# Performance work log

Measured on AMD Instinct MI355X. Metric: run time of the kernel, lower is better.

Reference implementation:

```python
import jax
import jax.numpy as jnp
from jax import lax

D_MODEL = 1024
BATCH = 16
SEQ = 256
DEPTH = 4
DEC_BATCH = 2
DEC_SEQ = 1024
PAST_LEN = 512

GRID_W = 64
N_AB = (DEPTH + 1) // 2
N_C = DEPTH // 2
D_FF = 4 * D_MODEL
EPS = 1e-6
ROPE_BASE = 10000.0
Q_BLOCK = 128
H_A = 4
DK_A = D_MODEL // 16
DV_A = D_MODEL // 8
GK_RANK = 16
GATE_NORM = 16.0
GLA_CHUNK = 64
H_B = 8
KV_B = 2
G_B = H_B // KV_B
D_B = 64
WINDOW = 128
WIN_BLOCK = 128
AB_SPLITS = (H_A * DK_A, H_A * DK_A, H_A * DV_A, H_A * DV_A, 2 * GK_RANK, H_B * D_B, KV_B * D_B, KV_B * D_B)
AB_IN = 2 * H_A * DK_A + 2 * H_A * DV_A + 2 * GK_RANK + H_B * D_B + 2 * KV_B * D_B
MIX_AB = H_A * DV_A + H_B * D_B
H_C = 16
NOPE_C = 64
ROPE_C = 32
V_C = 64
Q_LORA = 384
KV_LORA = 256
DOWN_C = Q_LORA + KV_LORA + ROPE_C


def rmsnorm(x, g):
    xf = x.astype(jnp.float32)
    y = xf * lax.rsqrt(jnp.mean(xf * xf, axis=-1, keepdims=True) + EPS)
    return (y * g.astype(jnp.float32)).astype(x.dtype)


def split_last(x, sizes):
    out, o = [], 0
    for s in sizes:
        out.append(x[..., o:o + s])
        o += s
    return out


def rope_2d(x, rows, cols):
    hd = x.shape[-1]
    nf = hd // 4
    inv = ROPE_BASE ** (-jnp.arange(nf, dtype=jnp.float32) / nf)
    ang = jnp.stack([rows[:, None] * inv, cols[:, None] * inv], axis=1)
    ang = ang.reshape((ang.shape[0],) + (1,) * (x.ndim - 3) + (2, nf))
    cos, sin = jnp.cos(ang), jnp.sin(ang)
    xr = x.astype(jnp.float32).reshape(x.shape[:-1] + (2, 2, nf))
    x1, x2 = xr[..., 0, :], xr[..., 1, :]
    out = jnp.stack([x1 * cos - x2 * sin, x1 * sin + x2 * cos], axis=-2)
    return out.reshape(x.shape).astype(x.dtype)


def adaln(cvec, w_mod, b_mod):
    m = jax.nn.silu(cvec) @ w_mod + b_mod
    m = m.reshape(cvec.shape[0], 1, 6, D_MODEL)
    return [m[:, :, i] for i in range(6)]


def pre(x, g, shift, scale):
    return rmsnorm(x, g) * (1 + scale) + shift


def post(x, out, g, gate):
    return x + gate * rmsnorm(out, g)


def sq_relu_mlp(h, w1, w2):
    return jnp.square(jax.nn.relu(h @ w1)) @ w2


def gla_chunked(q, k, v, g, s0):
    B, L, H, _ = q.shape
    dv = v.shape[-1]
    nc = L // GLA_CHUNK

    def chunks(a):
        return a.astype(jnp.float32).reshape(B, nc, GLA_CHUNK, H, a.shape[-1]).transpose(1, 0, 3, 2, 4)

    causal = jnp.tril(jnp.ones((GLA_CHUNK, GLA_CHUNK), dtype=bool))

    def step(s, inp):
        qc, kc, vc, gc = inp
        b = jnp.cumsum(gc, axis=2)
        o_inter = jnp.einsum('bhtd,bhde->bhte', qc * jnp.exp(b), s)
        diff = b[:, :, :, None, :] - b[:, :, None, :, :]
        decay = jnp.exp(jnp.where(causal[:, :, None], diff, -jnp.inf))
        att = jnp.einsum('bhtsd,bhsd->bhts', qc[:, :, :, None, :] * decay, kc)
        o_intra = jnp.einsum('bhts,bhse->bhte', att, vc)
        b_last = b[:, :, -1:, :]
        s_new = jnp.exp(b_last[:, :, 0, :])[..., None] * s + jnp.einsum('bhsd,bhse->bhde', kc * jnp.exp(b_last - b), vc)
        return s_new, o_inter + o_intra

    s_fin, o = lax.scan(step, s0.astype(jnp.float32), (chunks(q), chunks(k), chunks(v), chunks(g)))
    o = o.transpose(1, 0, 3, 2, 4).reshape(B, L, H, dv)
    return o, s_fin


def dense_attn(q, k, v, scale, sink=None):
    B, Lq, KV, G, d = q.shape
    nb = Lq // Q_BLOCK
    qb = q.reshape(B, nb, Q_BLOCK, KV, G, d).transpose(1, 0, 2, 3, 4, 5)

    def block(qblk):
        s = jnp.einsum('bqkgd,bskd->bkgqs', qblk, k).astype(jnp.float32) * scale
        if sink is not None:
            sk = jnp.broadcast_to(sink.astype(jnp.float32).reshape(1, KV, G, 1, 1), s.shape[:-1] + (1,))
            p = jax.nn.softmax(jnp.concatenate([sk, s], axis=-1), axis=-1)[..., 1:]
        else:
            p = jax.nn.softmax(s, axis=-1)
        return jnp.einsum('bkgqs,bskd->bqkgd', p.astype(v.dtype), v)

    o = lax.map(block, qb)
    return o.transpose(1, 0, 2, 3, 4, 5).reshape(B, Lq, KV, G, v.shape[-1])


def banded_attn(q, k, v, k_ctx, v_ctx, scale, sink):
    B, L, KV, G, d = q.shape
    W = WIN_BLOCK
    nb = L // W
    Lc = k_ctx.shape[1]
    qb = q.reshape(B, nb, W, KV, G, d)

    def band(a):
        ap = jnp.pad(a, ((0, 0), (W, W), (0, 0), (0, 0))).reshape(B, nb + 2, W, KV, a.shape[-1])
        return jnp.concatenate([ap[:, :-2], ap[:, 1:-1], ap[:, 2:]], axis=2)

    kb, vb = band(k), band(v)
    qi = jnp.arange(L).reshape(nb, W)
    ki = jnp.arange(nb)[:, None] * W - W + jnp.arange(3 * W)[None, :]
    mask = (ki[:, None, :] >= 0) & (ki[:, None, :] < L) & (jnp.abs(qi[:, :, None] - ki[:, None, :]) <= WINDOW)
    s_loc = jnp.einsum('bnqkgd,bnskd->bnkgqs', qb, kb).astype(jnp.float32) * scale
    s_loc = jnp.where(mask[None, :, None, None], s_loc, -jnp.inf)
    s_ctx = jnp.einsum('bnqkgd,bckd->bnkgqc', qb, k_ctx).astype(jnp.float32) * scale
    s_sink = jnp.broadcast_to(sink.astype(jnp.float32).reshape(1, 1, KV, G, 1, 1), s_ctx.shape[:-1] + (1,))
    p = jax.nn.softmax(jnp.concatenate([s_sink, s_ctx, s_loc], axis=-1), axis=-1)
    p_ctx = p[..., 1:1 + Lc].astype(v.dtype)
    p_loc = p[..., 1 + Lc:].astype(v.dtype)
    o = jnp.einsum('bnkgqc,bckd->bnqkgd', p_ctx, v_ctx) + jnp.einsum('bnkgqs,bnskd->bnqkgd', p_loc, vb)
    return o.reshape(B, L, KV, G, v.shape[-1])


def mixer_ab(h, w_in, w_gk_f, b_gk_f, w_gk_b, b_gk_b, g_gla, sink, w_out, ctx=None, pos=None):
    B, L, _ = h.shape
    q_a, k_a, v_a, g_a, gk_lo, q_b, k_b, v_b = split_last(h @ w_in, AB_SPLITS)
    q_a = q_a.reshape(B, L, H_A, DK_A) * (DK_A ** -0.5)
    k_a = k_a.reshape(B, L, H_A, DK_A)
    v_a = v_a.reshape(B, L, H_A, DV_A)

    def log_decay(lo, w, b):
        return (jax.nn.log_sigmoid((lo @ w + b).astype(jnp.float32)) / GATE_NORM).reshape(B, L, H_A, DK_A)

    ld_f = log_decay(gk_lo[..., :GK_RANK], w_gk_f, b_gk_f)
    ld_b = log_decay(gk_lo[..., GK_RANK:], w_gk_b, b_gk_b)
    if ctx is None:
        s0_f = jnp.zeros((B, H_A, DK_A, DV_A), jnp.float32)
        s0_b = jnp.zeros((B, H_A, DK_A, DV_A), jnp.float32)
    else:
        s0_f, s0_b, k_ctx, v_ctx = ctx
    rev = lambda a: jnp.flip(a, axis=1)
    o_fwd, s_fwd = gla_chunked(q_a, k_a, v_a, ld_f, s0_f)
    o_bwd, s_bwd = gla_chunked(rev(q_a), rev(k_a), rev(v_a), rev(ld_b), s0_b)
    o_gla = (o_fwd + rev(o_bwd)).astype(h.dtype)
    o_gla = rmsnorm(o_gla, g_gla) * jax.nn.silu(g_a.reshape(B, L, H_A, DV_A))

    q_b = q_b.reshape(B, L, H_B, D_B)
    k_b = k_b.reshape(B, L, KV_B, D_B)
    v_b = v_b.reshape(B, L, KV_B, D_B)
    scale = D_B ** -0.5
    sink_g = sink.reshape(KV_B, G_B)
    if ctx is None:
        o_swa = dense_attn(q_b.reshape(B, L, KV_B, G_B, D_B), k_b, v_b, scale, sink_g)
        new = (s_fwd.astype(h.dtype), s_bwd.astype(h.dtype), k_b, v_b)
    else:
        rows, cols = pos
        q_b = rope_2d(q_b, rows, cols)
        k_b = rope_2d(k_b, rows, cols)
        o_swa = banded_attn(q_b.reshape(B, L, KV_B, G_B, D_B), k_b, v_b, k_ctx, v_ctx, scale, sink_g)
        new = None
    out = jnp.concatenate([o_gla.reshape(B, L, H_A * DV_A), o_swa.reshape(B, L, H_B * D_B)], axis=-1) @ w_out
    return out, new


def mla_expand(c_kv, k_rope, w_ukv):
    B, L, _ = c_kv.shape
    kv = (c_kv @ w_ukv).reshape(B, L, H_C, NOPE_C + V_C)
    k = jnp.concatenate([kv[..., :NOPE_C], jnp.broadcast_to(k_rope[:, :, None, :], (B, L, H_C, ROPE_C))], axis=-1)
    return k, kv[..., NOPE_C:]


def mixer_c(h, w_down, g_q, g_kv, w_uq, w_ukv, w_o, ctx=None, pos=None):
    B, L, _ = h.shape
    c_q, c_kv, k_rope = split_last(h @ w_down, (Q_LORA, KV_LORA, ROPE_C))
    q = (rmsnorm(c_q, g_q) @ w_uq).reshape(B, L, H_C, NOPE_C + ROPE_C)
    c_kv = rmsnorm(c_kv, g_kv)
    if ctx is None:
        k, v = mla_expand(c_kv, k_rope, w_ukv)
        new = (c_kv, k_rope)
    else:
        rows, cols = pos
        q = jnp.concatenate([q[..., :NOPE_C], rope_2d(q[..., NOPE_C:], rows, cols)], axis=-1)
        k, v = mla_expand(c_kv, rope_2d(k_rope, rows, cols), w_ukv)
        ckv_ctx, kr_ctx = ctx
        k_c, v_c = mla_expand(ckv_ctx, kr_ctx, w_ukv)
        k = jnp.concatenate([k_c, k], axis=1)
        v = jnp.concatenate([v_c, v], axis=1)
        new = None
    o = dense_attn(q[:, :, :, None, :], k, v, (NOPE_C + ROPE_C) ** -0.5)
    return o.reshape(B, L, H_C * V_C) @ w_o, new


def setup_inputs(seed: int = 0) -> dict:
    key = jax.random.key(seed)
    ks = jax.random.split(key, 32)

    def nrm(k, shape, scale):
        return jax.random.normal(k, shape, jnp.float32) * scale

    return {
        'x_prompt': nrm(ks[0], (BATCH, SEQ, D_MODEL), 1.0),
        'x_sample': nrm(ks[1], (DEC_BATCH, DEC_SEQ, D_MODEL), 1.0),
        'state_gla_fwd': nrm(ks[2], (DEC_BATCH, N_AB, H_A, DK_A, DV_A), 0.5),
        'state_gla_bwd': nrm(ks[3], (DEC_BATCH, N_AB, H_A, DK_A, DV_A), 0.5),
        'cache_swa_k': nrm(ks[4], (DEC_BATCH, N_AB, PAST_LEN, KV_B, D_B), 1.0),
        'cache_swa_v': nrm(ks[5], (DEC_BATCH, N_AB, PAST_LEN, KV_B, D_B), 1.0),
        'cache_mla_ckv': nrm(ks[6], (DEC_BATCH, N_C, PAST_LEN, KV_LORA), 1.0),
        'cache_mla_kr': nrm(ks[7], (DEC_BATCH, N_C, PAST_LEN, ROPE_C), 1.0),
        'c': nrm(ks[8], (DEC_BATCH, D_MODEL), 1.0),
        'c_ctx': nrm(ks[9], (D_MODEL,), 1.0),
        'w_mod': nrm(ks[10], (DEPTH, D_MODEL, 6 * D_MODEL), 0.5 * D_MODEL ** -0.5),
        'b_mod': nrm(ks[11], (DEPTH, 6 * D_MODEL), 0.02),
        'g_norm': 1.0 + nrm(ks[12], (DEPTH, 4, D_MODEL), 0.05),
        'w_ff1': nrm(ks[13], (DEPTH, D_MODEL, D_FF), D_MODEL ** -0.5),
        'w_ff2': nrm(ks[14], (DEPTH, D_FF, D_MODEL), D_FF ** -0.5),
        'w_in_ab': nrm(ks[15], (N_AB, D_MODEL, AB_IN), D_MODEL ** -0.5),
        'w_gk_f': nrm(ks[16], (N_AB, GK_RANK, H_A * DK_A), GK_RANK ** -0.5),
# ... rest of the reference not shown
```

## Files before the change

### kernel.hip

```cpp
#include <hip/hip_runtime.h>
#include <hip/hip_cooperative_groups.h>
#include <cstdio>
#include <cstdint>
namespace cg = cooperative_groups;

#ifndef MK_ONE_LAUNCH
#define MK_ONE_LAUNCH 1
#endif

#define LAS __attribute__((address_space(3)))
#define GAS __attribute__((address_space(1)))
typedef unsigned short bf16_t;
typedef short bf16x8 __attribute__((ext_vector_type(8)));
typedef float f32x4 __attribute__((ext_vector_type(4)));
typedef float f32x2 __attribute__((ext_vector_type(2)));
typedef unsigned u32x4 __attribute__((ext_vector_type(4)));
typedef unsigned u32x2 __attribute__((ext_vector_type(2)));

constexpr int D = 1024, TP = 4096, TS = 2048, T = TP + TS, FF = 4096;
constexpr int NPROJ = 2336, NPROJ_PAD = 2560, NDOWN = 672, NDOWN_PAD = 768;
constexpr int C_QA = 0, C_KA = 256, C_VA = 512, C_GA = 1024, C_LO = 1536, C_QB = 1568, C_KB = 2080, C_VB = 2208;
constexpr float EPS = 1e-6f;
constexpr int NTHREADS = 512, NWAVES = 8;
constexpr int LDS_BYTES = 147456;
// ... 108 lines not shown
                    u32x4 w; w.x = cvt_pk_bf16(v0[0], v0[1]); w.y = cvt_pk_bf16(v0[2], v0[3]); w.z = cvt_pk_bf16(v1[0], v1[1]); w.w = cvt_pk_bf16(v1[2], v1[3]);
                    *(u32x4*)(rowp + bj * HALF) = w; } }
    }
};
struct EpiF32 {
    static constexpr bool PERM = true;
    float* O; int ldc; int npn; size_t split_stride;
    __device__ __forceinline__ void operator()(const f32x4 (&acc)[2][2][4][2], const Unit& u, int wr, int wc, int fr, int fq) const {
        const int s = u.pn / npn, pn = u.pn - s * npn;
        float* base = O + (size_t)s * split_stride;
        const int row0 = u.pm * BM + wr * 64 + fr, col0 = pn * BM + wc * 32 + 8 * fq;
#pragma unroll
        for (int ai = 0; ai < 2; ++ai)
#pragma unroll
            for (int m = 0; m < 4; ++m) { __builtin_amdgcn_sched_barrier(0); float* rowp = base + (size_t)(row0 + ai * HALF + m * 16) * ldc + col0;
#pragma unroll
                for (int bj = 0; bj < 2; ++bj) { *(f32x4*)(rowp + bj * HALF) = acc[ai][bj][m][0]; *(f32x4*)(rowp + bj * HALF + 4) = acc[ai][bj][m][1]; } }
    }
};

template <class Epi, class Sched>
__device__ __forceinline__ void gemm_phase(LAS unsigned char* lds, const Gemm g, const Sched& S, const Epi& E, const int tid) {
    const int wid = __builtin_amdgcn_readfirstlane(tid >> 6), lane = tid & 63, wr = wid >> 2, wc = wid & 3, fr = lane & 15, fq = lane >> 4;
    const int K = g.K, nt = K / BK;
    unsigned voffA[2], voffB[2];
#pragma unroll
    for (int i = 0; i < 2; ++i) { int R, C; stage_rc(tid * 16 + i * 8192, R, C); const int Rb = Epi::PERM ? ((R & ~31) + perm32(R & 31)) : R;
        voffA[i] = (unsigned)(R * g.lda + C) * 2u; voffB[i] = (unsigned)(Rb * g.ldb + C) * 2u; }
    const size_t kstep = (size_t)(BK * 2);
    const size_t hstepA = (size_t)HALF * g.lda * 2, hstepB = (size_t)HALF * g.ldb * 2;
    const size_t tstepA = 2 * hstepA, tstepB = 2 * hstepB;
    const unsigned ldsw = (unsigned)wid * 1024u;
    const int aoff = lds_byte(wr * 64 + fr, fq * 8), boff = lds_byte(wc * 32 + fr, fq * 8);
#define PG8_SA(b, h) (((b) * 2 + (h)) * HTB)
#define PG8_SB(b, h) ((4 + (b) * 2 + (h)) * HTB)
#define PG8_STAGE(bufoff, gbase, voff) do { _Pragma("unroll") for (int _i = 0; _i < 2; ++_i) \
        __builtin_amdgcn_global_load_lds((const unsigned*)((const char*)(gbase) + (voff)[_i]), (LAS unsigned*)(lds + (bufoff) + ldsw + _i * 8192), 16, 0, 0); } while (0)
#define PG8_LDA(dst, b, h) do { _Pragma("unroll") for (int m = 0; m < 4; ++m) _Pragma("unroll") for (int k = 0; k < 2; ++k) dst[m][k] = *(const LAS bf16x8*)(lds + PG8_SA(b, h) + aoff + m * 2048 + k * 1024); } while (0)
#define PG8_LDB(dst, b, h) do { _Pragma("unroll") for (int n = 0; n < 2; ++n) _Pragma("unroll") for (int k = 0; k < 2; ++k) dst[n][k] = *(const LAS bf16x8*)(lds + PG8_SB(b, h) + boff + n * 2048 + k * 1024); } while (0)
#define PG8_MMA(ai, bj, At, Bt) do { __builtin_amdgcn_s_setprio(1); _Pragma("unroll") for (int m = 0; m < 4; ++m) _Pragma("unroll") for (int n = 0; n < 2; ++n) _Pragma("unroll") for (int k = 0; k < 2; ++k) \
        acc[ai][bj][m][n] = __builtin_amdgcn_mfma_f32_16x16x32_bf16(Bt[n][k], At[m][k], acc[ai][bj][m][n], 0, 0, 0); __builtin_amdgcn_s_setprio(0); } while (0)
#define PG8_WAIT_V(n) asm volatile("s_waitcnt vmcnt(" #n ")" ::: "memory")
#define PG8_WAIT_L(n) asm volatile("s_waitcnt lgkmcnt(" #n ")" ::: "memory")
#define PG8_BAR __builtin_amdgcn_s_barrier()
#define PG8_SCHED __builtin_amdgcn_sched_barrier(0)
#define PG8_UA(u) ((const char*)g.A + (size_t)(u).pm * tstepA + (size_t)((u).pn / g.npn) * (size_t)g.a_split * 2)
#define PG8_UB(u) ((const char*)g.Bt + (size_t)(u).pn * tstepB)
    Unit cur, nxt; int ui = 0;
    if (!S.next(0, cur)) return;
    f32x4 acc[2][2][4][2];
#pragma unroll
    for (int a = 0; a < 2; ++a)
#pragma unroll
        for (int b = 0; b < 2; ++b)
#pragma unroll
            for (int m = 0; m < 4; ++m)
#pragma unroll
                for (int n = 0; n < 2; ++n) acc[a][b][m][n] = (f32x4){0.f, 0.f, 0.f, 0.f};
    bf16x8 At[4][2], B0[2][2], B1[2][2];
    const char* cA = PG8_UA(cur); const char* cB = PG8_UB(cur);
    PG8_STAGE(PG8_SB(0, 0), cB, voffB); PG8_STAGE(PG8_SB(0, 1), cB + hstepB, voffB); PG8_STAGE(PG8_SA(0, 0), cA, voffA); PG8_STAGE(PG8_SA(0, 1), cA + hstepA, voffA);
    if (wr == 1) PG8_BAR;
    PG8_WAIT_V(2); PG8_BAR;
    PG8_STAGE(PG8_SB(1, 0), cB + kstep, voffB); PG8_STAGE(PG8_SA(1, 0), cA + kstep, voffA); PG8_STAGE(PG8_SB(1, 1), cB + hstepB + kstep, voffB);
    PG8_WAIT_V(6); PG8_BAR;
    for (;;) {
        const bool has_next = S.next(ui + 1, nxt);
        const char* nA = has_next ? PG8_UA(nxt) : cA; const char* nB = has_next ? PG8_UB(nxt) : cB;
        for (int t = 0; t < nt; t += 2) {
            const bool last = (t == nt - 2);
            const char* a1 = cA + (size_t)(t + 1) * kstep;
            const char* a2 = last ? nA : cA + (size_t)(t + 2) * kstep; const char* b2 = last ? nB : cB + (size_t)(t + 2) * kstep;
            const char* a3 = a2 + kstep; const char* b3 = b2 + kstep;
            PG8_LDB(B0, 0, 0); PG8_LDB(B1, 0, 1); PG8_SCHED; PG8_LDA(At, 0, 0); PG8_STAGE(PG8_SA(1, 1), a1 + hstepA, voffA);
            PG8_WAIT_V(8); PG8_WAIT_L(0); PG8_BAR; PG8_MMA(0, 0, At, B0); PG8_MMA(0, 1, At, B1); PG8_BAR; PG8_SCHED;
            PG8_LDA(At, 0, 1); PG8_STAGE(PG8_SB(0, 0), b2, voffB); PG8_STAGE(PG8_SB(0, 1), b2 + hstepB, voffB); PG8_STAGE(PG8_SA(0, 0), a2, voffA);
            PG8_WAIT_V(8); PG8_WAIT_L(0); PG8_BAR; PG8_MMA(1, 0, At, B0); PG8_MMA(1, 1, At, B1); PG8_BAR; PG8_SCHED;
            PG8_LDB(B0, 1, 0); PG8_LDB(B1, 1, 1); PG8_SCHED; PG8_LDA(At, 1, 0); PG8_STAGE(PG8_SA(0, 1), a2 + hstepA, voffA);
            PG8_WAIT_V(8); PG8_WAIT_L(0); PG8_BAR; PG8_MMA(0, 0, At, B0); PG8_MMA(0, 1, At, B1); PG8_BAR; PG8_SCHED;
            PG8_LDA(At, 1, 1); PG8_STAGE(PG8_SB(1, 0), b3, voffB); PG8_STAGE(PG8_SB(1, 1), b3 + hstepB, voffB); PG8_STAGE(PG8_SA(1, 0), a3, voffA);
            PG8_WAIT_V(8); PG8_WAIT_L(0); PG8_BAR; PG8_MMA(1, 0, At, B0); PG8_MMA(1, 1, At, B1); PG8_BAR; PG8_SCHED;
        }
        if (wr == 0) PG8_BAR;
        E(acc, cur, wr, wc, fr, fq);
        if (!has_next) break;
#pragma unroll
        for (int a = 0; a < 2; ++a)
#pragma unroll
            for (int b = 0; b < 2; ++b)
#pragma unroll
                for (int m = 0; m < 4; ++m)
#pragma unroll
                    for (int n = 0; n < 2; ++n) acc[a][b][m][n] = (f32x4){0.f, 0.f, 0.f, 0.f};
        cur = nxt; cA = nA; cB = nB; ++ui;
        if (wr == 1) PG8_BAR;
    }
    PG8_WAIT_V(0);
    PG8_BAR;
#undef PG8_SA
#undef PG8_SB
#undef PG8_STAGE
#undef PG8_LDA
#undef PG8_LDB
#undef PG8_MMA
#undef PG8_WAIT_V
#undef PG8_WAIT_L
#undef PG8_BAR
#undef PG8_SCHED
#undef PG8_UA
#undef PG8_UB
}
}

struct Args { const float* in[29]; float* out; unsigned char* ws; int ph_lo, ph_hi; };
struct Ctx { unsigned char* ws; float* out; int z, tid, bid, G; };

#define MFMA16(a, b, c) __builtin_amdgcn_mfma_f32_16x16x32_bf16((a), (b), (c), 0, 0, 0)

__device__ __forceinline__ void transpose_load(const float* W, int N, int item, int lane, float (&wv)[32]) {
    const int nblk = N / 32, kb = item / nblk, nb = item % nblk, k0 = 64 * kb, n0 = 32 * nb;
#pragma unroll
    for (int i = 0; i < 32; ++i) { const int kk = 2 * i + (lane >> 5); wv[i] = W[(size_t)(k0 + kk) * N + n0 + (lane & 31)]; }
}
__device__ __forceinline__ void transpose_finish(int N, bf16_t* WT, int npad, int ksub, LAS float* scr, int item, int lane, const float (&wv)[32]) {
    const int nblk = N / 32, kb = item / nblk, nb = item % nblk, k0 = 64 * kb, n0 = 32 * nb;
#pragma unroll
    for (int i = 0; i < 32; ++i) { const int kk = 2 * i + (lane >> 5); scr[kk * 33 + (lane & 31)] = wv[i]; }
    asm volatile("s_waitcnt lgkmcnt(0)" ::: "memory");
    const int c = lane & 7;
    const int ks = k0 / ksub, kin = k0 - ks * ksub;
    bf16_t* dbase = WT + (size_t)ks * npad * ksub + kin + 8 * c;
#pragma unroll
    for (int j = 0; j < 4; ++j) { const int n = (lane >> 3) + 8 * j; const LAS float* s = scr + (8 * c) * 33 + n;
        u32x4 o; o.x = pk2(s[0 * 33], s[1 * 33]); o.y = pk2(s[2 * 33], s[3 * 33]); o.z = pk2(s[4 * 33], s[5 * 33]); o.w = pk2(s[6 * 33], s[7 * 33]);
        *(u32x4*)(dbase + (size_t)(n0 + n) * ksub) = o; }
    asm volatile("s_waitcnt lgkmcnt(0)" ::: "memory");
}

struct MatDesc { const float* W; bf16_t* WT; int K, N, npad, ksub, items; };
__device__ __forceinline__ MatDesc get_mat(const Args& a, const Ctx& cx, int mi) {
    MatDesc m; unsigned char* ws = cx.ws;
    if (mi < 4)       { m.W = (a.in[13] + cx.z) + (size_t)mi * D * FF; m.WT = (bf16_t*)(ws + WS_WFF1) + (size_t)mi * FF * D; m.K = D; m.N = FF; m.npad = FF; m.ksub = D; }
    else if (mi < 8)  { const int l = mi - 4; m.W = (a.in[14] + cx.z) + (size_t)l * FF * D; m.WT = (bf16_t*)(ws + WS_WFF2) + (size_t)l * FF * D; m.K = FF; m.N = D; m.npad = D; m.ksub = FF / 2; }
    else if (mi < 10) { const int i = mi - 8; m.W = (a.in[15] + cx.z) + (size_t)i * D * NPROJ; m.WT = (bf16_t*)(ws + WS_WIN) + (size_t)i * NPROJ_PAD * D; m.K = D; m.N = NPROJ; m.npad = NPROJ_PAD; m.ksub = D; }
    else if (mi < 12) { const int i = mi - 10; m.W = (a.in[22] + cx.z) + (size_t)i * D * D; m.WT = (bf16_t*)(ws + WS_WOUT) + (size_t)i * D * D; m.K = D; m.N = D; m.npad = D; m.ksub = D / 2; }
    else if (mi < 14) { const int i = mi - 12; m.W = (a.in[23] + cx.z) + (size_t)i * D * NDOWN; m.WT = (bf16_t*)(ws + WS_WDOWN) + (size_t)i * NDOWN_PAD * D; m.K = D; m.N = NDOWN; m.npad = NDOWN_PAD; m.ksub = D / 2; }
    else if (mi < 16) { const int i = mi - 14; m.W = (a.in[26] + cx.z) + (size_t)i * 384 * 1536; m.WT = (bf16_t*)(ws + WS_WUQ) + (size_t)i * 1536 * 384; m.K = 384; m.N = 1536; m.npad = 1536; m.ksub = 384; }
    else if (mi < 18) { const int i = mi - 16; m.W = (a.in[27] + cx.z) + (size_t)i * 256 * 2048; m.WT = (bf16_t*)(ws + WS_WUKV) + (size_t)i * 2048 * 256; m.K = 256; m.N = 2048; m.npad = 2048; m.ksub = 256; }
    else              { const int i = mi - 18; m.W = (a.in[28] + cx.z) + (size_t)i * D * D; m.WT = (bf16_t*)(ws + WS_WO) + (size_t)i * D * D; m.K = D; m.N = D; m.npad = D; m.ksub = D / 2; }
    m.items = (m.K / 64) * (m.N / 32);
    return m;
}

__device__ __forceinline__ void prologue(const Args& a, const Ctx& cx, LAS unsigned char* lds) {
    const int tid = cx.tid, lane = tid & 63, wave = tid >> 6, G = cx.G, bid = cx.bid;
    unsigned char* ws = cx.ws;
    {
        LAS float* sc = (LAS float*)lds;
        LAS float* red = (LAS float*)(lds + 12288);
        for (int i = tid; i < 3 * D; i += NTHREADS) { const int g = i >> 10, k = i & 1023; const float v = (g == 0) ? (a.in[9] + cx.z)[k] : (a.in[8] + cx.z)[(g - 1) * D + k]; sc[i] = silu_f(v); }
        __syncthreads();
        float* MOD = (float*)(ws + WS_MOD);
        for (int it = bid; it < 4 * 48; it += G) {
            const int l = it / 48, jb = it % 48, jq = tid & 31, kg = tid >> 5, j = jb * 128 + jq * 4;
            const float* wp = (a.in[10] + cx.z) + ((size_t)l * D + kg * 64) * 6144 + j;
            f32x4 a0 = {0.f, 0.f, 0.f, 0.f}, a1 = a0, a2 = a0;
#pragma unroll 32
            for (int k = 0; k < 64; ++k) { const f32x4 w = *(const f32x4*)(wp + (size_t)k * 6144); const int kk = kg * 64 + k;
                a0 += w * sc[kk]; a1 += w * sc[D + kk]; a2 += w * sc[2 * D + kk]; }
#pragma unroll
            for (int e = 0; e < 4; ++e) { red[(kg * 3 + 0) * 128 + jq * 4 + e] = a0[e]; red[(kg * 3 + 1) * 128 + jq * 4 + e] = a1[e]; red[(kg * 3 + 2) * 128 + jq * 4 + e] = a2[e]; }
            __syncthreads();
            if (tid < 384) { const int g = tid >> 7, jj = tid & 127; float s = 0.f;
#pragma unroll
                for (int q = 0; q < 16; ++q) s += red[(q * 3 + g) * 128 + jj];
                MOD[((size_t)l * 3 + g) * 6144 + jb * 128 + jj] = s + (a.in[11] + cx.z)[(size_t)l * 6144 + jb * 128 + jj]; }
            __syncthreads();
        }
    }
    __syncthreads();
    {
        LAS float* scr = (LAS float*)(lds + wave * 16384);
        const int gw = bid * NWAVES + wave, NGW = G * NWAVES;
        int mi = 0, base = 0;
        MatDesc m = get_mat(a, cx, 0);
        int g = gw;
        while (mi < 20 && g - base >= m.items) { base += m.items; ++mi; if (mi < 20) m = get_mat(a, cx, mi); }
        float wv[32];
        if (mi < 20) transpose_load(m.W, m.N, g - base, lane, wv);
        while (mi < 20) {
            const MatDesc mc = m; const int itc = g - base;
            g += NGW;
            while (mi < 20 && g - base >= m.items) { base += m.items; ++mi; if (mi < 20) m = get_mat(a, cx, mi); }
            float wn[32];
            if (mi < 20) transpose_load(m.W, m.N, g - base, lane, wn);
            transpose_finish(mc.N, mc.WT, mc.npad, mc.ksub, scr, itc, lane, wv);
#pragma unroll
            for (int i = 0; i < 32; ++i) wv[i] = wn[i];
        }
    }
    {
        const size_t gt = (size_t)bid * NTHREADS + tid, NGT = (size_t)G * NTHREADS;
        for (int i = 0; i < 2; ++i) {
            u32x4* z1 = (u32x4*)((bf16_t*)(ws + WS_WIN) + (size_t)i * NPROJ_PAD * D + (size_t)NPROJ * D);
            for (size_t x = gt; x < (size_t)(NPROJ_PAD - NPROJ) * D / 8; x += NGT) z1[x] = (u32x4){0u, 0u, 0u, 0u};
            for (int ks = 0; ks < 2; ++ks) {
                u32x4* z2 = (u32x4*)((bf16_t*)(ws + WS_WDOWN) + (size_t)i * NDOWN_PAD * D + (size_t)ks * NDOWN_PAD * (D / 2) + (size_t)NDOWN * (D / 2));
                for (size_t x = gt; x < (size_t)(NDOWN_PAD - NDOWN) * (D / 2) / 8; x += NGT) z2[x] = (u32x4){0u, 0u, 0u, 0u}; }
        }
        f32x2* tab64 = (f32x2*)(ws + WS_TAB); f32x2* tab32 = tab64 + 64 * 16;
        for (size_t x = gt; x < 64 * 16; x += NGT) { const int pos = (int)x >> 4, f = (int)x & 15; const float inv = powf(10000.f, -(float)f / 16.f); const float ang = (float)pos * inv; tab64[x] = (f32x2){cosf(ang), sinf(ang)}; }
        for (size_t x = gt; x < 64 * 8; x += NGT) { const int pos = (int)x >> 3, f = (int)x & 7; const float inv = powf(10000.f, -(float)f / 8.f); const float ang = (float)pos * inv; tab32[x] = (f32x2){cosf(ang), sinf(ang)}; }
        bf16_t* csk = (bf16_t*)(ws + WS_CSK); bf16_t* csv = (bf16_t*)(ws + WS_CSV);
        for (size_t x = gt; x < (size_t)2 * 2 * 512 * 128 / 4; x += NGT) {
            const size_t e = x * 4; const int b = (int)(e / (2 * 65536)), i = (int)(e / 65536) & 1; const size_t r = e % 65536;
            const size_t d = ((size_t)(i * 2 + b)) * 65536 + r;
            const f32x4 k = *(const f32x4*)((a.in[4] + cx.z) + e), v = *(const f32x4*)((a.in[5] + cx.z) + e);
            *(u32x2*)(csk + d) = (u32x2){pk2(k[0], k[1]), pk2(k[2], k[3])};
            *(u32x2*)(csv + d) = (u32x2){pk2(v[0], v[1]), pk2(v[2], v[3])};
        }
    }
}

__device__ __forceinline__ int mod_group(int r) { return r < TP ? 0 : 1 + ((r - TP) >> 10); }

__device__ __forceinline__ void pre_rows(const Args& a, const Ctx& cx, int l) {
    constexpr int RB = 3;
    const int lane = cx.tid & 63, gw = cx.bid * NWAVES + (cx.tid >> 6), NGW = cx.G * NWAVES;
    const float* MOD = (const float*)(cx.ws + WS_MOD) + (size_t)l * 3 * 6144;
    const float* gA = (a.in[12] + cx.z) + (size_t)l * 4 * D;
    bf16_t* H = (bf16_t*)(cx.ws + WS_H);
    for (int rb = gw * RB; rb < T; rb += NGW * RB) {
        f32x4 v[RB][4], vg[4]; float s[RB];
#pragma unroll
        for (int j = 0; j < 4; ++j) vg[j] = *(const f32x4*)(gA + lane * 4 + 256 * j);
#pragma unroll
        for (int q = 0; q < RB; ++q) { const int r = (rb + q < T) ? rb + q : T - 1;
            const float* xr = (r < TP) ? (a.in[0] + cx.z) + (size_t)r * D : (a.in[1] + cx.z) + (size_t)(r - TP) * D;
            float t = 0.f;
#pragma unroll
            for (int j = 0; j < 4; ++j) { v[q][j] = *(const f32x4*)(xr + lane * 4 + 256 * j); t += v[q][j][0] * v[q][j][0] + v[q][j][1] * v[q][j][1] + v[q][j][2] * v[q][j][2] + v[q][j][3] * v[q][j][3]; }
            s[q] = t; }
#pragma unroll
        for (int off = 1; off < 64; off <<= 1) {
#pragma unroll
            for (int q = 0; q < RB; ++q) s[q] += __shfl_xor(s[q], off); }
#pragma unroll
        for (int q = 0; q < RB; ++q) { const int r = rb + q; if (r >= T) continue;
            const float rstd = rsqrtf(s[q] * (1.f / D) + EPS);
            const float* m = MOD + (size_t)mod_group(r) * 6144;
#pragma unroll
            for (int j = 0; j < 4; ++j) { const int c = lane * 4 + 256 * j;
                const f32x4 sh = *(const f32x4*)(m + c), scl = *(const f32x4*)(m + D + c);
                const f32x4 h = v[q][j] * rstd * vg[j] * (scl + 1.f) + sh;
                *(u32x2*)(H + (size_t)r * D + c) = (u32x2){pk2(h[0], h[1]), pk2(h[2], h[3])}; } }
    }
}

__device__ __forceinline__ void post_rows(const Args& a, const Ctx& cx, bool x_from_input, const float* gate_base  , const float* gB,
                                          bool has_next, const float* gC, const float* shift_base, const float* scale_base, bool dry) {
    constexpr int RB = 3;
    const int lane = cx.tid & 63, gw = cx.bid * NWAVES + (cx.tid >> 6), NGW = cx.G * NWAVES;
    const bf16_t* OUT = (const bf16_t*)(cx.ws + WS_OUT);
    bf16_t* H = dry ? (bf16_t*)(cx.ws + WS_U + 24 * MiB) : (bf16_t*)(cx.ws + WS_H);
    float* xout = dry ? (float*)(cx.ws + WS_U) : cx.out;
    for (int rb = gw * RB; rb < T; rb += NGW * RB) {
        f32x4 o[RB][4], x[RB][4]; float s[RB], s2[RB]; size_t mg[RB];
        const size_t mg0 = (size_t)mod_group(rb < T ? rb : T - 1) * 6144;
        f32x4 vgB[4], vgt[4];
#pragma unroll
        for (int j = 0; j < 4; ++j) { const int c = lane * 4 + 256 * j; vgB[j] = *(const f32x4*)(gB + c); vgt[j] = *(const f32x4*)(gate_base + mg0 + c); }
#pragma unroll
        for (int q = 0; q < RB; ++q) { const int r = (rb + q < T) ? rb + q : T - 1;
            const float* xr = x_from_input ? ((r < TP) ? (a.in[0] + cx.z) + (size_t)r * D : (a.in[1] + cx.z) + (size_t)(r - TP) * D) : cx.out + (size_t)r * D;
            mg[q] = (size_t)mod_group(r) * 6144;
#pragma unroll
            for (int j = 0; j < 4; ++j) { const int c = lane * 4 + 256 * j;
                { const u32x2 p0 = *(const u32x2*)(OUT + (size_t)r * D + c), p1 = *(const u32x2*)(OUT + OUT_SPLIT + (size_t)r * D + c);
                  o[q][j] = (f32x4){bflo(p0.x) + bflo(p1.x), bfhi(p0.x) + bfhi(p1.x), bflo(p0.y) + bflo(p1.y), bfhi(p0.y) + bfhi(p1.y)}; }
                x[q][j] = *(const f32x4*)(xr + c); } }
#pragma unroll
        for (int q = 0; q < RB; ++q) { float t = 0.f;
#pragma unroll
            for (int j = 0; j < 4; ++j) t += o[q][j][0] * o[q][j][0] + o[q][j][1] * o[q][j][1] + o[q][j][2] * o[q][j][2] + o[q][j][3] * o[q][j][3];
            s[q] = t; }
#pragma unroll
        for (int off = 1; off < 64; off <<= 1) {
#pragma unroll
            for (int q = 0; q < RB; ++q) s[q] += __shfl_xor(s[q], off); }
#pragma unroll
        for (int q = 0; q < RB; ++q) { const int r = rb + q; const float rstd = rsqrtf(s[q] * (1.f / D) + EPS); float t = 0.f;
            const bool same = (mg[q] == mg0);
#pragma unroll
            for (int j = 0; j < 4; ++j) { const int c = lane * 4 + 256 * j;
                const f32x4 gt = same ? vgt[j] : *(const f32x4*)(gate_base + mg[q] + c);
                x[q][j] = x[q][j] + gt * (o[q][j] * rstd * vgB[j]);
                if (r < T) *(f32x4*)(xout + (size_t)r * D + c) = x[q][j];
                t += x[q][j][0] * x[q][j][0] + x[q][j][1] * x[q][j][1] + x[q][j][2] * x[q][j][2] + x[q][j][3] * x[q][j][3]; }
            s2[q] = t; }
        if (has_next) {
            f32x4 vgC[4], vsh[4], vsc[4];
#pragma unroll
            for (int j = 0; j < 4; ++j) { const int c = lane * 4 + 256 * j; vgC[j] = *(const f32x4*)(gC + c); vsh[j] = *(const f32x4*)(shift_base + mg0 + c); vsc[j] = *(const f32x4*)(scale_base + mg0 + c); }
#pragma unroll
            for (int off = 1; off < 64; off <<= 1) {
#pragma unroll
                for (int q = 0; q < RB; ++q) s2[q] += __shfl_xor(s2[q], off); }
#pragma unroll
            for (int q = 0; q < RB; ++q) { const int r = rb + q; const float rstd2 = rsqrtf(s2[q] * (1.f / D) + EPS);
                const bool same = (mg[q] == mg0);
#pragma unroll
                for (int j = 0; j < 4; ++j) { const int c = lane * 4 + 256 * j;
                    const f32x4 sh = same ? vsh[j] : *(const f32x4*)(shift_base + mg[q] + c), scl = same ? vsc[j] : *(const f32x4*)(scale_base + mg[q] + c);
                    const f32x4 h = x[q][j] * rstd2 * vgC[j] * (scl + 1.f) + sh;
                    if (r < T) *(u32x2*)(H + (size_t)r * D + c) = (u32x2){pk2(h[0], h[1]), pk2(h[2], h[3])}; } }
        }
    }
}

__device__ __forceinline__ void mla_mid(const Args& a, const Ctx& cx, int i) {
    constexpr int RB = 3;
    const int lane = cx.tid & 63, gw = cx.bid * NWAVES + (cx.tid >> 6), NGW = cx.G * NWAVES;
    const float* DOWN = (const float*)(cx.ws + WS_OUT);
    bf16_t* CQ = (bf16_t*)(cx.ws + WS_CQ); bf16_t* CKV = (bf16_t*)(cx.ws + WS_CKV); bf16_t* KR = (bf16_t*)(cx.ws + WS_KR);
    const float* gq = (a.in[24] + cx.z) + (size_t)i * 384; const float* gkv = (a.in[25] + cx.z) + (size_t)i * 256;
    const f32x2* tab32 = (const f32x2*)(cx.ws + WS_TAB) + 64 * 16;
    for (int r = T + gw; r < T + 1024; r += NGW) {
        const int rr = r - T, b = rr >> 9, j = rr & 511;
        const float* src = (a.in[6] + cx.z) + ((size_t)((b * 2 + i) * 512 + j)) * 256;
        float v[4];
#pragma unroll
        for (int q = 0; q < 4; ++q) v[q] = src[lane + 64 * q];
        const float kr = (lane < 32) ? (a.in[7] + cx.z)[((size_t)((b * 2 + i) * 512 + j)) * 32 + lane] : 0.f;
#pragma unroll
        for (int q = 0; q < 4; ++q) CKV[(size_t)r * 256 + lane + 64 * q] = (bf16_t)f2bf(v[q]);
        if (lane < 32) KR[(size_t)r * 32 + lane] = (bf16_t)f2bf(kr);
    }
    for (int rb = gw * RB; rb < T; rb += NGW * RB) {
        float q[RB][6], kv[RB][4], kr[RB], ot[RB], sq[RB], sk[RB], vq[6], vk[4];
#pragma unroll
        for (int j = 0; j < 6; ++j) vq[j] = gq[lane + 64 * j];
#pragma unroll
        for (int j = 0; j < 4; ++j) vk[j] = gkv[lane + 64 * j];
#pragma unroll
        for (int u = 0; u < RB; ++u) { const int r = (rb + u < T) ? rb + u : T - 1; const float* dr = DOWN + (size_t)r * NDOWN_PAD;
#pragma unroll
            for (int j = 0; j < 6; ++j) q[u][j] = dr[lane + 64 * j] + dr[DOWN_SPLIT + lane + 64 * j];
#pragma unroll
            for (int j = 0; j < 4; ++j) kv[u][j] = dr[384 + lane + 64 * j] + dr[DOWN_SPLIT + 384 + lane + 64 * j];
            kr[u] = dr[640 + (lane & 31)] + dr[DOWN_SPLIT + 640 + (lane & 31)];
            ot[u] = dr[640 + ((lane & 31) ^ 8)] + dr[DOWN_SPLIT + 640 + ((lane & 31) ^ 8)]; }
#pragma unroll
        for (int u = 0; u < RB; ++u) { float s = 0.f, t = 0.f;
#pragma unroll
// ... 382 lines not shown
    gla_vt_store(lds, tid, vpre);
    __syncthreads();
    {
        const int dir = w >> 2, tt = w & 3;
        const LAS bf16_t* Qm = (const LAS bf16_t*)(lds + (dir ? GL_QB : GL_QF)); const LAS bf16_t* Km = (const LAS bf16_t*)(lds + (dir ? GL_KB : GL_KF));
        LAS bf16_t* AT = (LAS bf16_t*)(lds + (dir ? GL_AB : GL_AF));
        bf16x8 af[2];
#pragma unroll
        for (int ks = 0; ks < 2; ++ks) af[ks] = *(const LAS bf16x8*)(Qm + (tt * 16 + fr) * 72 + ks * 32 + fq * 8);
#pragma unroll
        for (int st = 0; st < 4; ++st) { f32x4 acc = {0.f, 0.f, 0.f, 0.f};
#pragma unroll
            for (int ks = 0; ks < 2; ++ks) { const bf16x8 bfv = *(const LAS bf16x8*)(Km + (st * 16 + fr) * 72 + ks * 32 + fq * 8); acc = MFMA16(af[ks], bfv, acc); }
#pragma unroll
            for (int j = 0; j < 4; ++j) { const int t = tt * 16 + fq * 4 + j, s = st * 16 + fr; const bool keep = dir ? (s >= t) : (s <= t);
                AT[t * 72 + s] = (bf16_t)f2bf(keep ? acc[j] : 0.f); } }
    }
    __syncthreads();
    {
        const int tt = w & 3, eg = w >> 2;
        LAS float* OS = (LAS float*)(lds + GL_G);
        const LAS bf16_t* VT = (const LAS bf16_t*)(lds + GL_VT);
        bf16x8 a1[2], a2[2], a3[2], a4[2];
#pragma unroll
        for (int ks = 0; ks < 2; ++ks) { const int off = (tt * 16 + fr) * 72 + ks * 32 + fq * 8;
            a1[ks] = *(const LAS bf16x8*)((const LAS bf16_t*)(lds + GL_QF) + off); a2[ks] = *(const LAS bf16x8*)((const LAS bf16_t*)(lds + GL_AF) + off);
            a3[ks] = *(const LAS bf16x8*)((const LAS bf16_t*)(lds + GL_QB) + off); a4[ks] = *(const LAS bf16x8*)((const LAS bf16_t*)(lds + GL_AB) + off); }
        f32x4 accs[4];
#pragma unroll
        for (int q = 0; q < 4; ++q) { const int et = eg * 4 + q; f32x4 acc = {0.f, 0.f, 0.f, 0.f};
#pragma unroll
            for (int ks = 0; ks < 2; ++ks) { const int off = (et * 16 + fr) * 72 + ks * 32 + fq * 8;
                const bf16x8 b1 = *(const LAS bf16x8*)((const LAS bf16_t*)(lds + GL_STF) + off), b2 = *(const LAS bf16x8*)(VT + off), b3 = *(const LAS bf16x8*)((const LAS bf16_t*)(lds + GL_STB) + off);
                acc = MFMA16(a1[ks], b1, acc); acc = MFMA16(a2[ks], b2, acc); acc = MFMA16(a3[ks], b3, acc); acc = MFMA16(a4[ks], b2, acc); }
            accs[q] = acc; }
#pragma unroll
        for (int q = 0; q < 4; ++q)
#pragma unroll
            for (int j = 0; j < 4; ++j) OS[(tt * 16 + fq * 4 + j) * 128 + (eg * 4 + q) * 16 + fr] = accs[q][j];
    }
    __syncthreads();
    {
        const int t = tid >> 3, e0 = (tid & 7) * 16;
        const LAS float* OS = (const LAS float*)(lds + GL_G);
        float o[16]; float ss = 0.f;
#pragma unroll
        for (int e = 0; e < 16; ++e) { o[e] = OS[t * 128 + e0 + e]; ss += o[e] * o[e]; }
        ss += __shfl_xor(ss, 1); ss += __shfl_xor(ss, 2); ss += __shfl_xor(ss, 4);
        const float rstd = rsqrtf(ss * (1.f / 128.f) + EPS);
        float gt[16]; unpack8(gpre0, gt); unpack8(gpre1, gt + 8);
#pragma unroll
        for (int e = 0; e < 16; ++e) o[e] = o[e] * rstd * ggp[e >> 2][e & 3] * silu_f(gt[e]);
        bf16_t* op = MIX + (size_t)(tok0 + t) * D + h * 128 + e0;
        *(u32x4*)op = pack8(o); *(u32x4*)(op + 8) = pack8(o + 8);
    }
}


#define XB_TMO      128
#define XB_XCNT(j)  (256  + 64 * (j))
#define XB_XSUB(j)  (1280 + 64 * (j))
#define XB_XGEN(j)  (2304 + 64 * (j))
#define XB_TOP      3328
#define XB_TOPGEN   3392
#define XCD_BAR_WORDS 3456
#define XB_SPIN_CAP (1u << 18)
__device__ __forceinline__ unsigned xb_ld(unsigned* p)              { return __hip_atomic_load(p, __ATOMIC_RELAXED, __HIP_MEMORY_SCOPE_AGENT); }
__device__ __forceinline__ unsigned xb_add(unsigned* p, unsigned v) { return __hip_atomic_fetch_add(p, v, __ATOMIC_RELAXED, __HIP_MEMORY_SCOPE_AGENT); }
__device__ __forceinline__ unsigned xb_xcc_id() { return (unsigned)__builtin_amdgcn_s_getreg((3 << 11) | 20) & 0xFu; }
#define XB_SPIN(cond, bar) do { unsigned _sp = 0; while (cond) { __builtin_amdgcn_s_sleep(1); \
    if ((++_sp & 255u) == 0u) { if (xb_ld(&(bar)[XB_TMO])) break; if (_sp > XB_SPIN_CAP) { atomicAdd(&(bar)[XB_TMO], 1u); break; } } } } while (0)
struct XcdBarrier { unsigned* bar; unsigned x; volatile LAS unsigned* st; };
__device__ __forceinline__ XcdBarrier xcd_barrier_post(unsigned* bar, volatile LAS unsigned* st, const int tid) {
    XcdBarrier b; b.bar = bar; b.x = xb_xcc_id(); b.st = st;
    if (tid == 0) (void)xb_add(&bar[XB_XCNT(b.x)], 1u);
    return b;
}
__device__ __forceinline__ void xcd_barrier_complete(unsigned* bar, unsigned x, unsigned& nloc, unsigned& nx) {
    const unsigned G = gridDim.x * gridDim.y * gridDim.z;
    unsigned sum, cnt, mine, sp = 0u;
    for (;;) {
        sum = 0u; cnt = 0u; mine = 0u;
#pragma unroll
        for (unsigned j = 0; j < 16; ++j) { const unsigned c = xb_ld(&bar[XB_XCNT(j)]); sum += c; cnt += (c > 0u) ? 1u : 0u; mine = (j == x) ? c : mine; }
        if (sum == G) break;
        __builtin_amdgcn_s_sleep(1);
        if ((++sp & 255u) == 0u) { if (xb_ld(&bar[XB_TMO])) break; if (sp > XB_SPIN_CAP) { atomicAdd(&bar[XB_TMO], 1u); break; } }
    }
    nloc = mine > 0u ? mine : 1u; nx = cnt > 0u ? cnt : 1u;
}
__device__ __forceinline__ void xcd_barrier(const XcdBarrier& b, const int tid) {
    asm volatile("s_waitcnt vmcnt(0)" ::: "memory");
    __syncthreads();
    if (tid == 0) {
        unsigned* bar = b.bar;
        __builtin_amdgcn_s_waitcnt(0);
        unsigned nloc = b.st[0], nx = b.st[1];
        if (nloc == 0u) { xcd_barrier_complete(bar, b.x, nloc, nx); b.st[0] = nloc; b.st[1] = nx; }
        const unsigned old = xb_add(&bar[XB_XSUB(b.x)], 1u);
        const unsigned gen = old / nloc;
        if (old + 1u == (gen + 1u) * nloc) {
            __builtin_amdgcn_fence(__ATOMIC_RELEASE, "agent");
            asm volatile("s_waitcnt vmcnt(0)" ::: "memory");
            const unsigned og = xb_add(&bar[XB_TOP], 1u);
            const unsigned tg = og / nx;
            if (og + 1u == (tg + 1u) * nx) xb_add(&bar[XB_TOPGEN], 1u);
            else XB_SPIN(xb_ld(&bar[XB_TOPGEN]) == tg, bar);
            __builtin_amdgcn_fence(__ATOMIC_ACQUIRE, "agent");
            asm volatile("s_waitcnt vmcnt(0)" ::: "memory");
        } else {
            XB_SPIN(xb_ld(&bar[XB_TOPGEN]) == gen, bar);
            __builtin_amdgcn_fence(__ATOMIC_ACQUIRE, "agent");
            asm volatile("s_waitcnt vmcnt(0)" ::: "memory");
        }
    }
    __syncthreads();
}

enum { K_PRO = 0, K_PRE, K_G1, K_A1, K_A2, K_DOWN, K_MID, K_UQKV, K_MLA, K_OUTP, K_POST1, K_FF1, K_FF2, K_POST2 };
constexpr int N_PHASES = 2 + 2 * 8 + 2 * 9;
#ifndef EN_MASK
#define EN_MASK 0xFFFFFFFFu
#endif
#define ENB(k) (((EN_MASK) >> (k)) & 1u)
#ifndef DUP_MASK
#define DUP_MASK 0u
#endif
#ifndef BAR_REPS
#define BAR_REPS 1
#endif

__global__ void __launch_bounds__(NTHREADS, 2) mega_fwd(Args args) {
    extern __shared__ __attribute__((aligned(16))) unsigned char lds_raw[];
    LAS unsigned char* lds = (LAS unsigned char*)lds_raw;
    const int lo = args.ph_lo, hi = args.ph_hi;
    const int wave_s = __builtin_amdgcn_readfirstlane((int)(threadIdx.x >> 6));
#define MY_TID(dst) do { int _l; asm volatile("v_mbcnt_lo_u32_b32 %0, -1, 0\n\tv_mbcnt_hi_u32_b32 %0, -1, %0" : "=v"(_l)); dst = wave_s * 64 + _l; } while (0)
    {
        int tid0; MY_TID(tid0);
        volatile LAS unsigned* bst = (volatile LAS unsigned*)(lds + LDS_BYTES - 64);
        if (tid0 < 2) bst[tid0] = 0u;
        __syncthreads();
        (void)xcd_barrier_post((unsigned*)(args.ws + WS_CTL), bst, tid0);
    }
    for (int p = lo; p < hi; ++p) {
        int kind, l;
        if (p == 0) { kind = K_PRO; l = 0; }
        else if (p == 1) { kind = K_PRE; l = 0; }
        else {
            const int q = p - 2, pair = q / 17, r = q - pair * 17;
            if (r < 8) { l = 2 * pair; kind = (r == 0) ? K_G1 : (r == 1) ? K_A1 : (r == 2) ? K_A2 : (r == 3) ? K_OUTP : (r == 4) ? K_POST1 : (r == 5) ? K_FF1 : (r == 6) ? K_FF2 : K_POST2; }
            else { const int r2 = r - 8; l = 2 * pair + 1; kind = (r2 == 0) ? K_DOWN : (r2 == 1) ? K_MID : (r2 == 2) ? K_UQKV : (r2 == 3) ? K_MLA : (r2 == 4) ? K_OUTP : (r2 == 5) ? K_POST1 : (r2 == 6) ? K_FF1 : (r2 == 7) ? K_FF2 : K_POST2; }
        }
        const int reps = ((DUP_MASK >> kind) & 1u) ? 2 : 1;
        for (int rep = 0; rep < reps; ++rep) {
        if (rep) __syncthreads();
        Ctx cx; cx.z = 0; MY_TID(cx.tid); cx.bid = blockIdx.x; cx.G = gridDim.x;
        asm volatile("" : "+s"(cx.z), "+s"(kind), "+s"(l), "+v"(cx.tid), "+s"(cx.bid), "+s"(cx.G));
        cx.ws = args.ws + cx.z; cx.out = args.out + cx.z;
        unsigned char* ws = cx.ws;
        const int i = l >> 1, G = cx.G, bid = cx.bid;
        switch (kind) {
        case K_PRO: if (ENB(0)) prologue(args, cx, lds); break;
        case K_PRE: if (ENB(1)) pre_rows(args, cx, 0); break;
        case K_G1: if (ENB(2)) {
            pg8::Gemm g{(const bf16_t*)(ws + WS_H), (const bf16_t*)(ws + WS_WIN) + (size_t)i * NPROJ_PAD * D, T, NPROJ_PAD, D, D, D, NPROJ_PAD / 256, 0};
            pg8::StaticOrder S; S.init(T, NPROJ_PAD, G, bid);
            pg8::EpiProj E{(bf16_t*)(ws + WS_PROJ), cx.out, i};
            pg8::gemm_phase<pg8::EpiProj, pg8::StaticOrder>(lds, g, S, E, cx.tid);
        } break;
        case K_A1:
            if (G == 256) {
                if (bid < 128) { if (ENB(3)) swa_unit(args, cx, lds, i, bid); if (ENB(4)) gla_local_unit(args, cx, lds, i, bid); }
                else { const int q = bid - 128; if (ENB(3)) swa_unit(args, cx, lds, i, 128 + q);
                       if (ENB(4)) { gla_local_unit(args, cx, lds, i, 128 + 2 * q); gla_local_unit(args, cx, lds, i, 128 + 2 * q + 1); } }
            } else { for (int u = bid; u < 640; u += G) { if (u < 256) { if (ENB(3)) swa_unit(args, cx, lds, i, u); } else { if (ENB(4)) gla_local_unit(args, cx, lds, i, u - 256); } } }
            break;
        case K_A2:
            if (G == 256) {
                if (bid < 128) { if (ENB(5)) { gla_out_unit(args, cx, lds, i, 256 + bid); gla_out_unit(args, cx, lds, i, bid); } }
                else { if (ENB(5)) gla_out_unit(args, cx, lds, i, bid); }
            } else { for (int u = bid; u < 384; u += G) if (ENB(5)) gla_out_unit(args, cx, lds, i, u); }
            break;
        case K_MID: if (ENB(7)) mla_mid(args, cx, i); break;
        case K_UQKV: if (ENB(8)) {
            for (int s = 0; s < 2; ++s) {
                pg8::Gemm g;
                if (s == 0) g = pg8::Gemm{(const bf16_t*)(ws + WS_CQ), (const bf16_t*)(ws + WS_WUQ) + (size_t)i * 1536 * 384, T, 1536, 384, 384, 384, 6, 0};
                else        g = pg8::Gemm{(const bf16_t*)(ws + WS_CKV), (const bf16_t*)(ws + WS_WUKV) + (size_t)i * 2048 * 256, T + 1024, 2048, 256, 256, 256, 8, 0};
                pg8::StaticOrder S; S.init(g.M, g.N, G, (s == 0 || G != 256) ? bid : ((bid + 144) & 255));
                pg8::EpiBf16<0> E{s == 0 ? (bf16_t*)(ws + WS_Q) : (bf16_t*)(ws + WS_KVX), g.N};
                pg8::gemm_phase<pg8::EpiBf16<0>, pg8::StaticOrder>(lds, g, S, E, cx.tid);
            }
        } break;
        case K_MLA: if (ENB(9)) {
            if (G == 256) {
                const int xcd = bid & 7, slot = bid >> 3, id = xcd * 4 + (slot >> 3);
                mla_unit(args, cx, lds, id * 8 + (slot & 7));
                mla_unit(args, cx, lds, 256 + bid);
            } else { for (int u = bid; u < 512; u += G) mla_unit(args, cx, lds, u); }
        } break;
        case K_DOWN: if (ENB(10)) {
            pg8::Gemm g{(const bf16_t*)(ws + WS_H), (const bf16_t*)(ws + WS_WDOWN) + (size_t)i * NDOWN_PAD * D, T, 2 * NDOWN_PAD, D / 2, D, D / 2, NDOWN_PAD / 256, D / 2};
            pg8::EpiF32 E{(float*)(ws + WS_OUT), NDOWN_PAD, NDOWN_PAD / 256, DOWN_SPLIT};
            pg8::StaticOrder S; S.init(g.M, g.N, G, bid);
            pg8::gemm_phase<pg8::EpiF32, pg8::StaticOrder>(lds, g, S, E, cx.tid);
        } break;
        case K_OUTP: case K_FF2: if (ENB(10)) {
            pg8::Gemm g;
            if (kind == K_OUTP) {
                const bf16_t* Wt = (l & 1) ? (const bf16_t*)(ws + WS_WO) + (size_t)i * D * D : (const bf16_t*)(ws + WS_WOUT) + (size_t)i * D * D;
                g = pg8::Gemm{(const bf16_t*)(ws + WS_MIX), Wt, T, 2 * D, D / 2, D, D / 2, 4, D / 2};
            } else {
                g = pg8::Gemm{(const bf16_t*)(ws + WS_U), (const bf16_t*)(ws + WS_WFF2) + (size_t)l * FF * D, T, 2 * D, FF / 2, FF, FF / 2, 4, FF / 2};
            }
            pg8::EpiSplitBf16 E{(bf16_t*)(ws + WS_OUT), D, 4, OUT_SPLIT};
            pg8::StaticOrder S; S.init(g.M, g.N, G, bid);
            pg8::gemm_phase<pg8::EpiSplitBf16, pg8::StaticOrder>(lds, g, S, E, cx.tid);
        } break;
        case K_FF1: if (ENB(12)) {
            pg8::Gemm g{(const bf16_t*)(ws + WS_H), (const bf16_t*)(ws + WS_WFF1) + (size_t)l * FF * D, T, FF, D, D, D, FF / 256, 0};
            pg8::StaticOrder S; S.init(T, FF, G, bid);
            pg8::EpiBf16<1> E{(bf16_t*)(ws + WS_U), FF};
            pg8::gemm_phase<pg8::EpiBf16<1>, pg8::StaticOrder>(lds, g, S, E, cx.tid);
        } break;
        case K_POST1: if (ENB(11)) {
            const float* MODL = (const float*)(ws + WS_MOD) + (size_t)l * 3 * 6144; const float* gN = (args.in[12] + cx.z) + (size_t)l * 4 * D;
            post_rows(args, cx, l == 0, MODL + 2 * D, gN + D, true, gN + 2 * D, MODL + 3 * D, MODL + 4 * D, rep + 1 < reps);
        } break;
        case K_POST2: if (ENB(14)) {
            const float* MODL = (const float*)(ws + WS_MOD) + (size_t)l * 3 * 6144; const float* gN = (args.in[12] + cx.z) + (size_t)l * 4 * D;
            const float* MODN = MODL + 3 * 6144; const float* gNn = gN + 4 * D;
            post_rows(args, cx, false, MODL + 5 * D, gN + 3 * D, l < 3, gNn, MODN, MODN + D, rep + 1 < reps);
        } break;
        default: break;
        }
        }
        if (p + 1 < hi) { if (hi < 0) cg::this_grid().sync(); else { XcdBarrier xb; xb.bar = (unsigned*)(args.ws + WS_CTL); xb.x = xb_xcc_id(); xb.st = (volatile LAS unsigned*)(lds + LDS_BYTES - 64); int tidb; MY_TID(tidb); for (int br = 0; br < BAR_REPS; ++br) xcd_barrier(xb, tidb); } }
    }
}

extern "C" void kernel_launch(void* const* d_in, const int* in_sizes, int n_in, void* d_out, int out_size, void* d_ws, size_t ws_size, hipStream_t stream) {
    static int grid = 0;
    if (grid == 0) {
        int dev = 0, cus = 0, per_cu = 0;
        hipGetDevice(&dev);
        hipDeviceGetAttribute(&cus, hipDeviceAttributeMultiprocessorCount, dev);
        hipFuncSetAttribute((const void*)mega_fwd, hipFuncAttributeMaxDynamicSharedMemorySize, LDS_BYTES);
        hipOccupancyMaxActiveBlocksPerMultiprocessor(&per_cu, (const void*)mega_fwd, NTHREADS, LDS_BYTES);
        if (per_cu < 1) { fprintf(stderr, "kernel_launch: occupancy query says %d blocks per CU\n", per_cu); per_cu = 1; }
        (void)hipGetLastError();
        grid = cus;
        if (ws_size < 256 * MiB) fprintf(stderr, "kernel_launch: workspace too small (%zu)\n", ws_size);
    }
    (void)hipMemsetAsync((char*)d_ws + WS_CTL, 0, CTL_BYTES, stream);
    Args a{};
    for (int i = 0; i < 29; ++i) a.in[i] = (const float*)d_in[i];
    a.out = (float*)d_out; a.ws = (unsigned char*)d_ws;
#if MK_ONE_LAUNCH
    a.ph_lo = 0; a.ph_hi = N_PHASES;
    void* kargs[] = {&a};
    hipError_t e = hipLaunchCooperativeKernel((const void*)mega_fwd, dim3(grid), dim3(NTHREADS), kargs, LDS_BYTES, stream);
    if (e != hipSuccess) fprintf(stderr, "cooperative launch failed: %s (grid %d)\n", hipGetErrorString(e), grid);
#else
    for (int p = 0; p < N_PHASES; ++p) {
        a.ph_lo = p; a.ph_hi = p + 1;
        hipLaunchKernelGGL(mega_fwd, dim3(grid), dim3(NTHREADS), LDS_BYTES, stream, a);
    }
#endif
}
```

Baseline: 1.372 ms.

## Defer later-layer weight transposes into idle blocks during FF1/FF2 phases

With a 256-block grid, the prologue now converts only layer-0 weights (FF1/FF2/in-proj/out-proj for layer 0). The remaining matrices are transposed to bf16 by otherwise-idle blocks (upper half during FF1, upper quarter during FF2) in layers 0-2, run as an extra repetition of those phases. The aim is to take weight conversion off the critical prologue and hide it behind GEMM phases that leave blocks underused. The risk is that the deferred transposes must finish before each matrix is first used, and the extra work can slow the phases it is added to.

```diff
diff --git a/kernel.hip b/kernel.hip
--- a/kernel.hip
+++ b/kernel.hip
@@ -284,10 +284,10 @@
     return m;
 }
 
-__device__ __forceinline__ void prologue(const Args& a, const Ctx& cx, LAS unsigned char* lds) {
+__device__ __forceinline__ void prologue(const Args& a, const Ctx& cx, LAS unsigned char* lds, const int mode, const int cg0, const int cgstride, const int cgend) {
     const int tid = cx.tid, lane = tid & 63, wave = tid >> 6, G = cx.G, bid = cx.bid;
     unsigned char* ws = cx.ws;
-    {
+    if (mode == 0) {
         LAS float* sc = (LAS float*)lds;
         LAS float* red = (LAS float*)(lds + 12288);
         for (int i = tid; i < 3 * D; i += NTHREADS) { const int g = i >> 10, k = i & 1023; const float v = (g == 0) ? (a.in[9] + cx.z)[k] : (a.in[8] + cx.z)[(g - 1) * D + k]; sc[i] = silu_f(v); }
@@ -314,24 +314,33 @@
     {
         LAS float* scr = (LAS float*)(lds + wave * 16384);
         const int gw = bid * NWAVES + wave, NGW = G * NWAVES;
-        int mi = 0, base = 0;
-        MatDesc m = get_mat(a, cx, 0);
-        int g = gw;
-        while (mi < 20 && g - base >= m.items) { base += m.items; ++mi; if (mi < 20) m = get_mat(a, cx, mi); }
+        const bool l0only = (mode == 0) && (G == 256);
+        const int nq = (mode == 1) ? 16 : (l0only ? 4 : 20);
+#define PRO_SEQ(q) ((mode == 1) ? (((q) == 0) ? 1 : ((q) == 1) ? 5 : ((q) == 2) ? 12 : ((q) == 3) ? 14 : ((q) == 4) ? 16 : ((q) == 5) ? 18 : ((q) == 6) ? 2 : ((q) == 7) ? 6 : ((q) == 8) ? 9 : ((q) == 9) ? 11 \
+                                  : ((q) == 10) ? 3 : ((q) == 11) ? 7 : ((q) == 12) ? 13 : ((q) == 13) ? 15 : ((q) == 14) ? 17 : 19) \
+                    : (l0only ? (((q) == 0) ? 0 : ((q) == 1) ? 4 : ((q) == 2) ? 8 : 10) : (q)))
+#define PRO_ADV() do { while (qi < nq && g - base >= m.items) { base += m.items; ++qi; if (qi < nq) m = get_mat(a, cx, PRO_SEQ(qi)); } } while (0)
+        int qi = 0, base = 0;
+        MatDesc m = get_mat(a, cx, PRO_SEQ(0));
+        int g = (mode == 1) ? cg0 : gw;
+        const int gstride = (mode == 1) ? cgstride : NGW, gend = (mode == 1) ? cgend : 0x7fffffff;
+        if (g >= gend) qi = nq;
+        PRO_ADV();
         float wv[32];
-        if (mi < 20) transpose_load(m.W, m.N, g - base, lane, wv);
-        while (mi < 20) {
+        if (qi < nq) transpose_load(m.W, m.N, g - base, lane, wv);
+        while (qi < nq) {
             const MatDesc mc = m; const int itc = g - base;
-            g += NGW;
-            while (mi < 20 && g - base >= m.items) { base += m.items; ++mi; if (mi < 20) m = get_mat(a, cx, mi); }
+            g += gstride;
+            if (g >= gend) qi = nq;
+            PRO_ADV();
             float wn[32];
-            if (mi < 20) transpose_load(m.W, m.N, g - base, lane, wn);
+            if (qi < nq) transpose_load(m.W, m.N, g - base, lane, wn);
             transpose_finish(mc.N, mc.WT, mc.npad, mc.ksub, scr, itc, lane, wv);
 #pragma unroll
             for (int i = 0; i < 32; ++i) wv[i] = wn[i];
         }
     }
-    {
+    if (mode == 0) {
         const size_t gt = (size_t)bid * NTHREADS + tid, NGT = (size_t)G * NTHREADS;
         for (int i = 0; i < 2; ++i) {
             u32x4* z1 = (u32x4*)((bf16_t*)(ws + WS_WIN) + (size_t)i * NPROJ_PAD * D + (size_t)NPROJ * D);
@@ -1020,16 +1029,25 @@
             if (r < 8) { l = 2 * pair; kind = (r == 0) ? K_G1 : (r == 1) ? K_A1 : (r == 2) ? K_A2 : (r == 3) ? K_OUTP : (r == 4) ? K_POST1 : (r == 5) ? K_FF1 : (r == 6) ? K_FF2 : K_POST2; }
             else { const int r2 = r - 8; l = 2 * pair + 1; kind = (r2 == 0) ? K_DOWN : (r2 == 1) ? K_MID : (r2 == 2) ? K_UQKV : (r2 == 3) ? K_MLA : (r2 == 4) ? K_OUTP : (r2 == 5) ? K_POST1 : (r2 == 6) ? K_FF1 : (r2 == 7) ? K_FF2 : K_POST2; }
         }
-        const int reps = ((DUP_MASK >> kind) & 1u) ? 2 : 1;
+        int cv_g0 = -1, cv_stride = 1, cv_end = 0;
+        if (gridDim.x == 256 && l < 3) {
+            const int bidx = blockIdx.x;
+            if (kind == K_FF1 && bidx >= 128) { cv_g0 = l * 6144 + (bidx - 128) * NWAVES + wave_s; cv_stride = 1024; cv_end = l * 6144 + 3072; }
+            else if (kind == K_FF2 && bidx >= 192) { cv_g0 = l * 6144 + 3072 + (bidx - 192) * NWAVES + wave_s; cv_stride = 512; cv_end = (l + 1) * 6144; }
+        }
+        const int kind0 = kind;
+        const int reps = (cv_g0 >= 0) ? 2 : (((DUP_MASK >> kind) & 1u) ? 2 : 1);
         for (int rep = 0; rep < reps; ++rep) {
         if (rep) __syncthreads();
+        int pmode = 0;
+        if (rep && cv_g0 >= 0) { kind = K_PRO; pmode = 1; } else kind = kind0;
         Ctx cx; cx.z = 0; MY_TID(cx.tid); cx.bid = blockIdx.x; cx.G = gridDim.x;
         asm volatile("" : "+s"(cx.z), "+s"(kind), "+s"(l), "+v"(cx.tid), "+s"(cx.bid), "+s"(cx.G));
         cx.ws = args.ws + cx.z; cx.out = args.out + cx.z;
         unsigned char* ws = cx.ws;
         const int i = l >> 1, G = cx.G, bid = cx.bid;
         switch (kind) {
-        case K_PRO: if (ENB(0)) prologue(args, cx, lds); break;
+        case K_PRO: if (ENB(0)) prologue(args, cx, lds, pmode, cv_g0, cv_stride, cv_end); break;
         case K_PRE: if (ENB(1)) pre_rows(args, cx, 0); break;
         case K_G1: if (ENB(2)) {
             pg8::Gemm g{(const bf16_t*)(ws + WS_H), (const bf16_t*)(ws + WS_WIN) + (size_t)i * NPROJ_PAD * D, T, NPROJ_PAD, D, D, D, NPROJ_PAD / 256, 0};
```

After: 1.347 ms. No clear change (-1.8%).
